# Optimization experiments

Measured on AMD Instinct MI355X. Metric: run time of the kernel, lower is better.

Reference implementation:

```python
import math
import jax, jax.numpy as jnp
from jax import lax

D_MODEL = 1024
BATCH = 32
SEQ = 256
DEPTH = 2
DEC_BATCH = 8
DEC_SEQ = 2048
PAST_LEN = 256

GRID_W = 64
HEAD_DIM = 64
N_HEADS_A = 8
N_KV_A = 2
N_HEADS_B = 8
N_KV_CACHE = N_KV_A + N_HEADS_B
WIN_R = 8
WIN_C = 16
Q_BLOCK = 128
ROPE_THETA = 10000.0
N_HEADS_C = 8
DK_C = 128
DV_C = 128
CONV_K = 3
CHUNK = 64
D_FF = 4 * D_MODEL
N_MOD = 6
EPS = 1e-6
ATTN_IN = (N_HEADS_A + 2 * N_KV_A + 3 * N_HEADS_B) * HEAD_DIM
ATTN_OUT = (N_HEADS_A + N_HEADS_B) * HEAD_DIM
DELTA_QKV = N_HEADS_C * (2 * DK_C + DV_C)
DELTA_OUT = N_HEADS_C * DV_C
DELTA_IN = DELTA_QKV + DELTA_OUT + 4 * N_HEADS_C


def split_last(x, sizes):
    offs, acc = [], 0
    for s in sizes[:-1]:
        acc += s
        offs.append(acc)
    return jnp.split(x, offs, axis=-1)


def rms_norm(x, g):
    xf = x.astype(jnp.float32)
    y = xf * lax.rsqrt(jnp.mean(xf * xf, axis=-1, keepdims=True) + EPS)
    return (y * g.astype(jnp.float32)).astype(x.dtype)


def l2_normalize(x):
    return x * lax.rsqrt(jnp.sum(x * x, axis=-1, keepdims=True) + EPS)


def modulation(cvec, w, b):
    m = jax.nn.silu(cvec) @ w + b
    return jnp.split(m[:, None, :], N_MOD, axis=-1)


def squared_relu_mlp(h, w1, w2):
    return jnp.square(jax.nn.relu(h @ w1)) @ w2


def axial_rope_tables(T, dtype):
    t = jnp.arange(T, dtype=jnp.int32)
    pos = jnp.stack([t // GRID_W, t % GRID_W], axis=-1).astype(jnp.float32)
    axis_dim = HEAD_DIM // 2
    inv_freq = 1.0 / (ROPE_THETA ** (jnp.arange(0, axis_dim, 2, dtype=jnp.float32) / axis_dim))
    ang = pos[:, :, None] * inv_freq
    return jnp.cos(ang).astype(dtype), jnp.sin(ang).astype(dtype)


def apply_axial_rope(x, cos, sin):
    B, T, H, _ = x.shape
    xs = x.reshape(B, T, H, 2, 2, HEAD_DIM // 4)
    x1, x2 = xs[..., 0, :], xs[..., 1, :]
    c = cos[None, :, None]
    s = sin[None, :, None]
    out = jnp.stack([x1 * c - x2 * s, x2 * c + x1 * s], axis=-2)
    return out.reshape(B, T, H, HEAD_DIM)


def blocked_attention(q, k, v):
    B, T = q.shape[:2]
    nb = T // Q_BLOCK
    qb = jnp.swapaxes(q.reshape(B, nb, Q_BLOCK, *q.shape[2:]), 0, 1)
    scale = HEAD_DIM ** -0.5

    def one_block(qi):
        s = jnp.einsum('bqkgd,bskd->bkgqs', qi, k).astype(jnp.float32) * scale
        p = jax.nn.softmax(s, axis=-1).astype(v.dtype)
        return jnp.einsum('bkgqs,bskd->bqkgd', p, v)

    o = lax.map(one_block, qb)
    return jnp.swapaxes(o, 0, 1).reshape(q.shape)


def neighbourhood_attention(q, k, v, k_ctx, v_ctx, rel_bias):
    B, T, H, hd = q.shape
    rows = T // GRID_W
    wr = min(WIN_R, rows)
    qg = q.reshape(B, rows, GRID_W, H, hd)
    kg = k.reshape(B, rows, GRID_W, H, hd)
    vg = v.reshape(B, rows, GRID_W, H, hd)
    cols = jnp.arange(GRID_W, dtype=jnp.int32)
    col_start = jnp.clip(cols - WIN_C // 2, 0, GRID_W - WIN_C)
    col_idx = col_start[:, None] + jnp.arange(WIN_C, dtype=jnp.int32)
    col_off = col_idx - cols[:, None] + (WIN_C - 1)
    n_loc = wr * WIN_C
    scale = hd ** -0.5

    def row_block(r):
        rs = jnp.clip(r - wr // 2, 0, rows - wr)
        kb = lax.dynamic_slice_in_dim(kg, rs, wr, axis=1)
        vb = lax.dynamic_slice_in_dim(vg, rs, wr, axis=1)
        kn = kb[:, :, col_idx]
        vn = vb[:, :, col_idx]
        qr = lax.dynamic_index_in_dim(qg, r, axis=1, keepdims=False)
        row_off = rs + jnp.arange(wr, dtype=jnp.int32) - r + (WIN_R - 1)
        bias = rel_bias[:, row_off][:, :, col_off].astype(jnp.float32)
        s_loc = jnp.einsum('bqhd,brqwhd->bhqrw', qr, kn).astype(jnp.float32) * scale
        s_loc = s_loc + jnp.transpose(bias, (0, 2, 1, 3))[None]
        s_ctx = jnp.einsum('bqhd,bphd->bhqp', qr, k_ctx).astype(jnp.float32) * scale
        s = jnp.concatenate([s_loc.reshape(B, H, GRID_W, n_loc), s_ctx], axis=-1)
        p = jax.nn.softmax(s, axis=-1).astype(v.dtype)
        p_loc = p[..., :n_loc].reshape(B, H, GRID_W, wr, WIN_C)
        p_ctx = p[..., n_loc:]
        return (jnp.einsum('bhqrw,brqwhd->bqhd', p_loc, vn)
                + jnp.einsum('bhqp,bphd->bqhd', p_ctx, v_ctx))

    out = lax.map(row_block, jnp.arange(rows, dtype=jnp.int32))
    return jnp.transpose(out, (1, 0, 2, 3, 4)).reshape(B, T, H, hd)


def attn_project(h, w_in, qn_a, kn_a, qn_b, kn_b):
    B, T, _ = h.shape
    sizes = tuple(n * HEAD_DIM for n in (N_HEADS_A, N_KV_A, N_KV_A, N_HEADS_B, N_HEADS_B, N_HEADS_B))
    parts = [p.reshape(B, T, -1, HEAD_DIM) for p in split_last(h @ w_in, sizes)]
    q_a, k_a, v_a, q_b, k_b, v_b = parts
    return (rms_norm(q_a, qn_a), rms_norm(k_a, kn_a), v_a,
            rms_norm(q_b, qn_b), rms_norm(k_b, kn_b), v_b)


def attn_mixer_context(h, w_in, qn_a, kn_a, qn_b, kn_b, w_out):
    B, T, _ = h.shape
    q_a, k_a, v_a, q_b, k_b, v_b = attn_project(h, w_in, qn_a, kn_a, qn_b, kn_b)
    o_a = blocked_attention(q_a.reshape(B, T, N_KV_A, N_HEADS_A // N_KV_A, HEAD_DIM), k_a, v_a)
    o_b = blocked_attention(q_b[:, :, :, None, :], k_b, v_b)
    o = jnp.concatenate([o_a.reshape(B, T, -1), o_b.reshape(B, T, -1)], axis=-1)
    return (o @ w_out, jnp.concatenate([k_a, k_b], axis=2), jnp.concatenate([v_a, v_b], axis=2))


def attn_mixer_latent(h, ctx_k, ctx_v, w_in, qn_a, kn_a, qn_b, kn_b, rel_bias, w_out):
    B, T, _ = h.shape
    q_a, k_a, v_a, q_b, k_b, v_b = attn_project(h, w_in, qn_a, kn_a, qn_b, kn_b)
    cos, sin = axial_rope_tables(T, h.dtype)
    q_a = apply_axial_rope(q_a, cos, sin)
    k_a = apply_axial_rope(k_a, cos, sin)
    k_all = jnp.concatenate([k_a, ctx_k[:, :, :N_KV_A]], axis=1)
    v_all = jnp.concatenate([v_a, ctx_v[:, :, :N_KV_A]], axis=1)
    o_a = blocked_attention(q_a.reshape(B, T, N_KV_A, N_HEADS_A // N_KV_A, HEAD_DIM), k_all, v_all)
    o_b = neighbourhood_attention(q_b, k_b, v_b, ctx_k[:, :, N_KV_A:], ctx_v[:, :, N_KV_A:], rel_bias)
    o = jnp.concatenate([o_a.reshape(B, T, -1), o_b.reshape(B, T, -1)], axis=-1)
    return o @ w_out


def centred_depthwise_conv(x, w):
    K = w.shape[0]
    return lax.conv_general_dilated(x, w.astype(x.dtype)[:, None, :], window_strides=(1,),
                                    padding=[((K - 1) // 2, K // 2)],
                                    dimension_numbers=('NWC', 'WIO', 'NWC'),
                                    feature_group_count=x.shape[-1])


def gated_delta_chunked(q, k, v, log_a, beta, s0):
    B, T, H, _ = q.shape
    DV = v.shape[-1]
    N = T // CHUNK

    def to_chunks(x):
        x = x.reshape(B, N, CHUNK, H, *x.shape[3:])
        return jnp.moveaxis(jnp.moveaxis(x, 1, 0), 3, 2)

    qc, kc, vc = to_chunks(q), to_chunks(k), to_chunks(v)
    bc = to_chunks(beta)
    g = jnp.cumsum(to_chunks(log_a), axis=-1)
    incl = jnp.tril(jnp.ones((CHUNK, CHUNK), dtype=bool))
    strict = jnp.tril(jnp.ones((CHUNK, CHUNK), dtype=bool), -1)
    diff = g[..., :, None] - g[..., None, :]
    decay = jnp.where(incl, jnp.exp(jnp.where(incl, diff, 0.0)), 0.0)
    kbeta = kc * bc[..., None]
    a_mat = jnp.where(strict, jnp.einsum('nbhid,nbhjd->nbhij', kbeta, kc) * decay, 0.0)
    m = a_mat + jnp.eye(CHUNK, dtype=a_mat.dtype)
    u = lax.linalg.triangular_solve(m, vc * bc[..., None], left_side=True, lower=True, unit_diagonal=True)
    w = lax.linalg.triangular_solve(m, kbeta * jnp.exp(g)[..., None], left_side=True, lower=True,
                                    unit_diagonal=True)

    def step(s, inp):
        qi, ki, ui, wi, gi, di = inp
        v_new = ui - jnp.einsum('bhck,bhkv->bhcv', wi, s)
        att = jnp.einsum('bhik,bhjk->bhij', qi, ki) * di
        o = (jnp.einsum('bhck,bhkv->bhcv', qi * jnp.exp(gi)[..., None], s)
             + jnp.einsum('bhij,bhjv->bhiv', att, v_new))
        g_last = gi[..., -1:]
        s = (s * jnp.exp(g_last)[..., None]
             + jnp.einsum('bhck,bhcv->bhkv', ki * jnp.exp(g_last - gi)[..., None], v_new))
        return s, o

    s_fin, o = lax.scan(step, s0, (qc, kc, u, w, g, decay))
    o = jnp.moveaxis(jnp.moveaxis(o, 2, 3), 0, 1).reshape(B, T, H, DV)
    return o, s_fin


def delta_project(h, w_in, conv_w, a_log, dt_bias):
    B, T, _ = h.shape
    qkv, z, ab = split_last(h @ w_in, (DELTA_QKV, DELTA_OUT, 4 * N_HEADS_C))
    qkv = jax.nn.silu(centred_depthwise_conv(qkv, conv_w))
    q, k, v = split_last(qkv, (N_HEADS_C * DK_C, N_HEADS_C * DK_C, N_HEADS_C * DV_C))
    q = l2_normalize(q.reshape(B, T, N_HEADS_C, DK_C).astype(jnp.float32)) * (DK_C ** -0.5)
    k = l2_normalize(k.reshape(B, T, N_HEADS_C, DK_C).astype(jnp.float32))
    v = v.reshape(B, T, N_HEADS_C, DV_C).astype(jnp.float32)
    ab = ab.astype(jnp.float32).reshape(B, T, 2, 2, N_HEADS_C)
    log_a = -jnp.exp(a_log.astype(jnp.float32)) * jax.nn.softplus(ab[:, :, 0] + dt_bias.astype(jnp.float32))
    beta = jax.nn.sigmoid(ab[:, :, 1])
    return q, k, v, z, log_a, beta


def bidirectional_delta(q, k, v, log_a, beta, s0_f, s0_b):
    flip = lambda t: jnp.flip(t, axis=1)
    o_f, s_f = gated_delta_chunked(q, k, v, log_a[:, :, 0], beta[:, :, 0], s0_f)
    o_b, s_b = gated_delta_chunked(flip(q), flip(k), flip(v), flip(log_a[:, :, 1]), flip(beta[:, :, 1]), s0_b)
    return o_f + flip(o_b), s_f, s_b


def delta_output(o, z, out_norm, w_out):
    B, T = o.shape[:2]
    zh = z.reshape(B, T, N_HEADS_C, DV_C)
    y = rms_norm(o.astype(z.dtype), out_norm) * jax.nn.silu(zh)
    return y.reshape(B, T, DELTA_OUT) @ w_out


def delta_mixer_context(h, w_in, conv_w, a_log, dt_bias, out_norm, w_out):
    q, k, v, z, log_a, beta = delta_project(h, w_in, conv_w, a_log, dt_bias)
# ... rest of the reference not shown
```

## Files before the change

### kernel.hip

```cpp
#include <hip/hip_runtime.h>
#include <hip/hip_cooperative_groups.h>
#include <cstdio>
namespace cg = cooperative_groups;

#define LAS __attribute__((address_space(3)))
#define DI __device__ __forceinline__
typedef unsigned short bf16_t;
typedef short bf16x8 __attribute__((ext_vector_type(8)));
typedef short s16x4 __attribute__((ext_vector_type(4)));
typedef float f32x2 __attribute__((ext_vector_type(2)));
typedef float f32x4 __attribute__((ext_vector_type(4)));
typedef float f32x16 __attribute__((ext_vector_type(16)));
typedef unsigned u32x2 __attribute__((ext_vector_type(2)));
typedef unsigned u32x4 __attribute__((ext_vector_type(4)));
typedef __bf16 nbf16x2 __attribute__((ext_vector_type(2)));

DI unsigned pk2(float a, float b) { f32x2 v = {a, b}; nbf16x2 r = __builtin_convertvector(v, nbf16x2); return __builtin_bit_cast(unsigned, r); }
DI float bf2f(unsigned short h) { return __builtin_bit_cast(float, (unsigned)h << 16); }
DI float bflo(unsigned w) { return __builtin_bit_cast(float, w << 16); }
DI float bfhi(unsigned w) { return __builtin_bit_cast(float, w & 0xffff0000u); }
DI float sigmoidf_(float x) { return __builtin_amdgcn_rcpf(1.0f + __expf(-x)); }
DI float siluf_(float x) { return x * __builtin_amdgcn_rcpf(1.0f + __expf(-x)); }
DI int opq(int x) { asm volatile("" : "+v"(x)); return x; }

constexpr int NTOK = 24576, NPR = 8192, DM = 1024;
constexpr int MODW = 6144;
constexpr size_t OUT_Y = 0, OUT_NEWK = 25165824, OUT_NEWV = OUT_NEWK + 5242880, OUT_NEWS = OUT_NEWV + 5242880;
constexpr size_t WS_MOD = 0;
constexpr size_t WS_WQKV1 = 1048576;
constexpr size_t WS_WZ1 = WS_WQKV1 + 3328ull * 1024 * 2;
constexpr size_t WS_WOUT1 = WS_WZ1 + 1024ull * 1024 * 2;
constexpr size_t WS_BIG = WS_WOUT1 + 1024ull * 1024 * 2;
constexpr size_t B_WIN0 = WS_BIG, B_WOUT0 = B_WIN0 + 2304ull * 1024 * 2, B_W1_0 = B_WOUT0 + 1024ull * 1024 * 2, B_W2_0 = B_W1_0 + 4096ull * 1024 * 2;
constexpr size_t B_H0 = B_W2_0 + 4096ull * 1024 * 2;
constexpr size_t B_Q = B_H0 + (size_t)NTOK * 1024 * 2;
constexpr size_t B_KS = B_Q + (size_t)NTOK * 1024 * 2;
constexpr size_t B_VTS = B_KS + 8ull * 2304 * 640 * 2;
constexpr size_t B_KP = B_VTS + 8ull * 2304 * 640 * 2;
constexpr size_t B_VTP = B_KP + 8192ull * 640 * 2;
constexpr size_t B_FF0 = B_Q;
constexpr size_t B_QKV1 = WS_BIG;
constexpr size_t B_AB = B_QKV1 + (size_t)NTOK * 3072 * 2;
constexpr size_t B_OF = B_AB + (size_t)NTOK * 32 * 4;
constexpr size_t B_OB = B_OF + (size_t)NTOK * 1024 * 2;
constexpr size_t B_H1 = B_OF;
constexpr size_t B_W1_1 = WS_BIG, B_W2_1 = B_W1_1 + 4096ull * 1024 * 2;
constexpr size_t B_H1B = B_W2_1 + 4096ull * 1024 * 2;
constexpr size_t B_Z = B_H1B + (size_t)NTOK * 1024 * 2;
constexpr size_t B_FF1 = B_Z;
constexpr size_t B_FFL0 = B_H0, B_FFL1 = B_H1B;
constexpr size_t B_PS = B_FFL0 + (size_t)NTOK * 4096 * 2;
constexpr size_t WS_NEED = B_PS + 8192ull * 1024 * 4;
static_assert(B_FFL1 + (size_t)NTOK * 4096 * 2 <= B_PS && B_OB + (size_t)NTOK * 1024 * 2 <= WS_NEED, "ws map (mlp)");
static_assert(B_VTP + 8192ull * 640 * 2 <= WS_NEED && B_FF0 + (size_t)NTOK * 2048 * 2 <= WS_NEED && B_FF1 + (size_t)NTOK * 2048 * 2 <= WS_NEED, "ws map");
static_assert(B_Z + (size_t)NTOK * 1024 * 2 <= B_AB, "z inside dead qkv region");
static_assert(WS_NEED <= 271868064ull, "ws budget");

constexpr int LDS_BYTES = 151552;

struct Params { const float* in[32]; float* out; unsigned char* ws; };

namespace pg8 {
constexpr int BM = 256, BK = 64, HALF = 128, HTB = HALF * BK * 2, STAGE_BYTES = 8 * HTB, NXCD = 8, WGM = 8;
DI int lds_byte(int r, int c) { const int st = (r >> 4) * 2 + (c >> 5), rr = r & 15, cc = c & 31, ob = rr * 64 + cc * 2; return st * 1024 + (ob ^ (((ob >> 9) & 1) << 5)); }
DI void stage_rc(int b, int& R, int& C) { const int st = b / 1024, sb = b % 1024, swz = sb ^ (((sb >> 9) & 1) << 5); R = (st >> 1) * 16 + swz / 64; C = (st & 1) * 32 + (swz % 64) / 2; }
struct Unit { int pm, pn, kofs, nt, mode; };
struct Gemm { const bf16_t* A; const bf16_t* Bt; int lda, ldb, M, N, K; };
struct StaticOrder {
    int nM, nN, nwg, G, c;
    DI void init(int M, int N, int G_, int c_) { nM = M / BM; nN = N / BM; nwg = nM * nN; G = G_; c = c_; }
    DI bool next(int i, Unit& u) const {
        const long L = (long)i * G + c; if (L >= nwg) return false;
        int wgid = (int)L; { const int q = nwg / NXCD, r = nwg % NXCD, xcd = wgid % NXCD, off = wgid / NXCD; wgid = (xcd < r ? xcd * (q + 1) : r * (q + 1) + (xcd - r) * q) + off; }
        const int nig = WGM * nN, gid = wgid / nig, fm = gid * WGM, gsz = (nM - fm) < WGM ? (nM - fm) : WGM;
        u.pm = fm + ((wgid % nig) % gsz); u.pn = (wgid % nig) / gsz; u.kofs = 0; u.nt = 0; u.mode = 0; return true;
    }
};

struct W2Order { int c, ntf;
    DI bool next(int i, Unit& u) const {
        const int x = c & 7, j = c >> 3;
        if (i == 0) { u.pm = 8 * x + (j >> 2); u.pn = j & 3; u.kofs = 0; u.nt = ntf; u.mode = 0; return true; }
        if (i == 1) { const int st = j >> 1; u.pm = 64 + 4 * x + (st >> 2); u.pn = st & 3; u.kofs = (j & 1) * (ntf * 32); u.nt = ntf / 2; u.mode = j & 1; return true; }
        return false; } };

template <class Epi, class Sched>
DI void gemm_phase(LAS unsigned char* lds, const Gemm g, const Sched& S, const Epi& E) {
    const int tid = opq(threadIdx.x), wid = __builtin_amdgcn_readfirstlane(tid >> 6), lane = tid & 63, wr = wid >> 2, wc = wid & 3, fr = lane & 15, fq = lane >> 4;
    const int K = g.K;
    unsigned voffA[2], voffB[2];
#pragma unroll
    for (int i = 0; i < 2; ++i) { int R, C; stage_rc(tid * 16 + i * 8192, R, C);
        voffA[i] = (unsigned)(R * g.lda + C) * 2u; voffB[i] = (unsigned)(R * g.ldb + C) * 2u; }
    const size_t kstep = (size_t)(BK * 2);
    const size_t hstepA = (size_t)HALF * g.lda * 2, hstepB = (size_t)HALF * g.ldb * 2;
    const size_t tstepA = 2 * hstepA, tstepB = 2 * hstepB;
    const unsigned ldsw = (unsigned)wid * 1024u;
    const int aoff = lds_byte(wr * 64 + fr, fq * 8), boff = lds_byte(wc * 32 + fr, fq * 8);
#define PG8_SA(b, h) (((b) * 2 + (h)) * HTB)
#define PG8_SB(b, h) ((4 + (b) * 2 + (h)) * HTB)
#define PG8_STAGE(bufoff, gbase, voff) do { _Pragma("unroll") for (int _i = 0; _i < 2; ++_i) \
        __builtin_amdgcn_global_load_lds((const unsigned*)((const char*)(gbase) + (voff)[_i]), (LAS unsigned*)(lds + (bufoff) + ldsw + _i * 8192), 16, 0, 0); } while (0)
#define PG8_LDA(dst, b, h) do { _Pragma("unroll") for (int m = 0; m < 4; ++m) _Pragma("unroll") for (int k = 0; k < 2; ++k) dst[m][k] = *(const LAS bf16x8*)(lds + PG8_SA(b, h) + aoff + m * 2048 + k * 1024); } while (0)
#define PG8_LDB(dst, b, h) do { _Pragma("unroll") for (int n = 0; n < 2; ++n) _Pragma("unroll") for (int k = 0; k < 2; ++k) dst[n][k] = *(const LAS bf16x8*)(lds + PG8_SB(b, h) + boff + n * 2048 + k * 1024); } while (0)
#define PG8_MMA(ai, bj, At, Bt) do { __builtin_amdgcn_s_setprio(1); _Pragma("unroll") for (int m = 0; m < 4; ++m) _Pragma("unroll") for (int n = 0; n < 2; ++n) _Pragma("unroll") for (int k = 0; k < 2; ++k) \
// ... 157 lines not shown
        const float* xin = inA ? ((u.pm < 32) ? inA + (size_t)row0 * DM : inB + (size_t)(row0 - NPR) * DM) : nullptr;
#pragma unroll
        for (int ai = 0; ai < 2; ++ai)
#pragma unroll
            for (int m = 0; m < 4; ++m) {
                const size_t ro = (size_t)(ai * 128 + m * 16) * DM + col0;
                bf16_t* xp = XB + (size_t)(row0 + ai * 128 + m * 16) * XBP + col0;
#pragma unroll
                for (int bj = 0; bj < 2; ++bj)
#pragma unroll
                    for (int n = 0; n < 2; ++n) {
                        if (u.mode == 0) {
                            f32x4 x;
                            if (xin) x = *(const f32x4*)(xin + ro + 32 * bj + 16 * n);
                            else { const u32x2 w = *(const u32x2*)(xp + 32 * bj + 16 * n); x = (f32x4){bflo(w.x), bfhi(w.x), bflo(w.y), bfhi(w.y)}; }
                            x = x + gv[bj][n] * acc[ai][bj][m][n];
                            u32x2 o; o.x = pk2(x.x, x.y); o.y = pk2(x.z, x.w);
                            *(u32x2*)(xp + 32 * bj + 16 * n) = o;
                        } else {
                            f32x4* pp = (f32x4*)(P + (size_t)(row0 - 16384) * DM + ro + 32 * bj + 16 * n);
                            f32x4 v = gv[bj][n] * acc[ai][bj][m][n];
                            if (accum) v = v + *pp;
                            *pp = v;
                        }
                    }
            }
    }
};

template <int ACT> struct EpiBf16 {
    bf16_t* O; int ldc;
    DI void operator()(const f32x4 (&acc)[2][2][4][2], const Unit& u, int wr, int wc, int fr, int fq) const {
        const int col0 = u.pn * 256 + wc * 64 + 4 * fq;
        const int row0 = u.pm * 256 + wr * 64 + fr;
#pragma unroll
        for (int ai = 0; ai < 2; ++ai)
#pragma unroll
            for (int m = 0; m < 4; ++m) {
                bf16_t* op = O + (size_t)(row0 + ai * 128 + m * 16) * ldc + col0;
#pragma unroll
                for (int bj = 0; bj < 2; ++bj)
#pragma unroll
                    for (int n = 0; n < 2; ++n) {
                        f32x4 v = acc[ai][bj][m][n];
                        if (ACT == 1) { v.x = fmaxf(v.x, 0.f); v.y = fmaxf(v.y, 0.f); v.z = fmaxf(v.z, 0.f); v.w = fmaxf(v.w, 0.f); v = v * v; }
                        u32x2 w; w.x = pk2(v.x, v.y); w.y = pk2(v.z, v.w);
                        *(u32x2*)(op + 32 * bj + 16 * n) = w;
                    }
            }
    }
};

struct EpiQKV1 {
    bf16_t* QKV; float* AB; bf16_t* ZL; int zp;
    DI void operator()(const f32x4 (&acc)[2][2][4][2], const Unit& u, int wr, int wc, int fr, int fq) const {
        const int row0 = u.pm * 256 + wr * 64 + fr;
        if (u.pn < 12) {
            const int col0 = u.pn * 256 + wc * 64 + 4 * fq;
#pragma unroll
            for (int ai = 0; ai < 2; ++ai)
#pragma unroll
                for (int m = 0; m < 4; ++m) {
                    bf16_t* op = QKV + (size_t)(row0 + ai * 128 + m * 16) * 3072 + col0;
#pragma unroll
                    for (int bj = 0; bj < 2; ++bj)
#pragma unroll
                        for (int n = 0; n < 2; ++n) {
                            const f32x4 v = acc[ai][bj][m][n];
                            u32x2 w; w.x = pk2(v.x, v.y); w.y = pk2(v.z, v.w);
                            *(u32x2*)(op + 32 * bj + 16 * n) = w;
                        }
                }
        } else if (u.pn > 12) {
            const int col0 = (u.pn - 13) * 256 + wc * 64 + 4 * fq;
#pragma unroll
            for (int ai = 0; ai < 2; ++ai)
#pragma unroll
                for (int m = 0; m < 4; ++m) {
                    bf16_t* op = ZL + (size_t)(row0 + ai * 128 + m * 16) * zp + col0;
#pragma unroll
                    for (int bj = 0; bj < 2; ++bj)
#pragma unroll
                        for (int n = 0; n < 2; ++n) {
                            const f32x4 v = acc[ai][bj][m][n];
                            u32x2 w; w.x = pk2(v.x, v.y); w.y = pk2(v.z, v.w);
                            *(u32x2*)(op + 32 * bj + 16 * n) = w;
                        }
                }
        } else if (wc == 0) {
#pragma unroll
            for (int ai = 0; ai < 2; ++ai)
#pragma unroll
                for (int m = 0; m < 4; ++m) {
                    float* op = AB + (size_t)(row0 + ai * 128 + m * 16) * 32 + 4 * fq;
#pragma unroll
                    for (int n = 0; n < 2; ++n) *(f32x4*)(op + 16 * n) = acc[ai][0][m][n];
                }
        }
    }
};

struct EpiQKV0 {
    bf16_t *Q, *KS, *VTS, *KP, *VTP; float *newk, *newv;
    const float *qna, *kna, *qnb, *knb;
    DI void operator()(const f32x4 (&acc)[2][2][4][2], const Unit& u, int wr, int wc, int fr, int fq) const {
        asm volatile("" : "+v"(fr), "+v"(fq));
        const int pn = u.pn; const bool prompt = u.pm < 32;
        int type, head; const float* gain = qna; bool rope = false;
        if (pn < 2) { type = 0; head = 4 * pn + wc; gain = qna; rope = true; }
        else if (pn == 2) { if (wc < 2) { type = 1; head = wc; gain = kna; rope = true; } else { type = 2; head = wc - 2; } }
        else if (pn < 5) { type = 0; head = 8 + 4 * (pn - 3) + wc; gain = qnb; }
        else if (pn < 7) { type = 1; head = 2 + 4 * (pn - 5) + wc; gain = knb; }
        else { type = 2; head = 2 + 4 * (pn - 7) + wc; }
        rope = rope && !prompt;
        float invf[4];
#pragma unroll
        for (int j = 0; j < 4; ++j) invf[j] = __builtin_amdgcn_exp2f(-(float)(4 * fq + j) * 0.83048202372184059f);
        const int row0 = u.pm * 256 + wr * 64 + fr;
#pragma unroll
        for (int ai = 0; ai < 2; ++ai)
#pragma unroll
            for (int m = 0; m < 4; ++m) {
                const int mg = row0 + ai * 128 + m * 16;
// ... 581 lines not shown
#pragma unroll
            for (int g = 0; g < 4; ++g) {
                const u32x2 vv = *(const LAS u32x2*)(VT + (32 * vb + r) * DP64 + (((4 * cb + g) ^ ((r >> 3) & 3) ^ ((vb & 1) << 2)) << 3) + 4 * hh);
                const float v4[4] = {bflo(vv.x), bfhi(vv.x), bflo(vv.y), bfhi(vv.y)};
#pragma unroll
                for (int j = 0; j < 4; ++j) {
                    const int c = 32 * cb + 8 * g + 4 * hh + j; const float eg = GT[128 + c];
                    rr[4 * g + j] = GT[64 + c] * (v4[j] - eg * ks[4 * g + j]);
                    O0[4 * g + j] = eg * qs[4 * g + j];
                }
            }
            store_tileT(RT, DP64, 32 * vb + r, 32 * cb, hh, rr, 1.0f);
        }
        __syncthreads();
        }
        {
            const f32x16 vn = mm64_tile(TM, RT, cb, vb, r, hh, zero16);
            f32x16 vs;
#pragma unroll
            for (int i = 0; i < 16; ++i) vs[i] = vn[i] * GT[192 + 32 * cb + crow_(i, hh)];
            store_tileT(VNT, DP64, 32 * vb + r, 32 * cb, hh, vn, 1.0f);
            store_tileT(VNST, DP64, 32 * vb + r, 32 * cb, hh, vs, 1.0f);
        }
        __syncthreads();
        {
            const f32x16 o = mm64_tile(ATT, VNT, cb, vb, r, hh, O0);
#pragma unroll
            for (int i = 0; i < 16; ++i) {
                const int c = 32 * cb + crow_(i, hh), t = dir ? t0 + 63 - c : t0 + c;
                OUT[(size_t)(m0 + t) * 1024 + h * 128 + 32 * vb + r] = (bf16_t)(pk2(o[i], 0.f) & 0xffffu);
            }
            const float egl = GT[256];
#pragma unroll
            for (int e = 0; e < 2; ++e) {
                f32x16 a = Sacc[e] * egl;
#pragma unroll
                for (int s2 = 0; s2 < 4; ++s2) {
                    const int row = 32 * kb + r, blk = (2 * s2 + hh) ^ ((row >> 3) & 7);
                    a = MFMA32(ldfrag(KNT, row, DP64, 8 * blk), ldfrag(VNST, 32 * (vb0 + e) + r, DP64, 16 * s2 + 8 * hh), a);
                }
                Sacc[e] = a;
            }
        }
        __syncthreads();
    }
    if (sfin) {
        const int lane = tid0 & 63, r = lane & 31, hh = lane >> 5, kb = w0 >> 1, vb0 = 2 * (w0 & 1);
#pragma unroll
        for (int e = 0; e < 2; ++e)
#pragma unroll
            for (int i = 0; i < 16; ++i) sfin[(size_t)(32 * kb + crow_(i, hh)) * 128 + 32 * (vb0 + e) + r] = Sacc[e][i];
    }
}
DI void delta_dispatch(LAS unsigned char* lds, int U, const bf16_t* QKV, const float* AB, const float* conv_w, const float* a_log, const float* dt_bias,
                       const float* state, float* news, bf16_t* OF, bf16_t* OB) {
    int b, h, dir, m0, T; const float* s0 = nullptr; float* sf = nullptr;
    if (U < 128) { b = U >> 4; h = (U >> 1) & 7; dir = U & 1; m0 = NPR + b * 2048; T = 2048; s0 = state + (size_t)((b * 2 + dir) * 8 + h) * 16384; }
    else { const int u = U - 128; b = u >> 4; h = (u >> 1) & 7; dir = u & 1; m0 = b * 256; T = 256; sf = news + (size_t)((b * 2 + dir) * 8 + h) * 16384; }
    const float Aexp = __expf(a_log[dir * 8 + h]), dtb = dt_bias[dir * 8 + h];
#ifdef DELTA_SEQ
    delta_unit(lds, QKV, AB, conv_w, Aexp, dtb, m0, T, h, dir, s0, sf, dir ? OB : OF);
#else
    delta_unit_chunked(lds, QKV, AB, conv_w, Aexp, dtb, m0, T, h, dir, s0, sf, dir ? OB : OF);
#endif
}

DI void y_phase(bf16_t* OF, const bf16_t* OB, const bf16_t* Z, int zp, const float* out_norm, int gw, int NGW, int lane) {
    for (int m = gw; m < NTOK; m += NGW) {
        const size_t off = (size_t)m * 1024 + 16 * lane;
        const u32x4 f0 = *(const u32x4*)(OF + off), f1 = *(const u32x4*)(OF + off + 8);
        const u32x4 b0 = *(const u32x4*)(OB + off), b1 = *(const u32x4*)(OB + off + 8);
        const size_t zoff = (size_t)m * zp + 16 * lane;
        const u32x4 z0 = *(const u32x4*)(Z + zoff), z1 = *(const u32x4*)(Z + zoff + 8);
        float o[16], z[16]; float ss = 0.f;
#pragma unroll
        for (int e = 0; e < 4; ++e) {
            o[2 * e] = bflo(f0[e]) + bflo(b0[e]); o[2 * e + 1] = bfhi(f0[e]) + bfhi(b0[e]);
            o[8 + 2 * e] = bflo(f1[e]) + bflo(b1[e]); o[8 + 2 * e + 1] = bfhi(f1[e]) + bfhi(b1[e]);
            z[2 * e] = bflo(z0[e]); z[2 * e + 1] = bfhi(z0[e]); z[8 + 2 * e] = bflo(z1[e]); z[8 + 2 * e + 1] = bfhi(z1[e]);
        }
#pragma unroll
        for (int e = 0; e < 16; ++e) ss += o[e] * o[e];
        ss += __shfl_xor(ss, 1); ss += __shfl_xor(ss, 2); ss += __shfl_xor(ss, 4);
        const float rstd = __builtin_amdgcn_rsqf(ss * (1.0f / 128.0f) + 1e-6f);
        const float* gn = out_norm + ((16 * lane) & 127);
        float y[16];
#pragma unroll
        for (int e = 0; e < 16; ++e) y[e] = o[e] * rstd * gn[e] * siluf_(z[e]);
        u32x4 w0, w1;
        w0.x = pk2(y[0], y[1]); w0.y = pk2(y[2], y[3]); w0.z = pk2(y[4], y[5]); w0.w = pk2(y[6], y[7]);
        w1.x = pk2(y[8], y[9]); w1.y = pk2(y[10], y[11]); w1.z = pk2(y[12], y[13]); w1.w = pk2(y[14], y[15]);
        *(u32x4*)(OF + off) = w0; *(u32x4*)(OF + off + 8) = w1;
    }
}

__global__ void __launch_bounds__(512, 2) fwd_megakernel(Params p) {
    extern __shared__ __attribute__((aligned(16))) unsigned char lds_raw[];
    LAS unsigned char* lds = (LAS unsigned char*)lds_raw;
    cg::grid_group grid = cg::this_grid();
    const int G = gridDim.x, bid = blockIdx.x, NGW = G * 8;
#define IDS() const int tid = opq(threadIdx.x), lane = tid & 63, wave = __builtin_amdgcn_readfirstlane(tid >> 6), gw = bid * 8 + wave; (void)gw; (void)lane; (void)tid
    unsigned char* ws = p.ws;
    float* mod = (float*)(ws + WS_MOD);
    float* Y = p.out + OUT_Y;
    bf16_t* XB = (bf16_t*)(p.out + OUT_Y) + 1024;
    bf16_t* WQKV1 = (bf16_t*)(ws + WS_WQKV1); bf16_t* WZ1 = (bf16_t*)(ws + WS_WZ1); bf16_t* WOUT1 = (bf16_t*)(ws + WS_WOUT1);
    bf16_t* WIN0 = (bf16_t*)(ws + B_WIN0); bf16_t* WOUT0 = (bf16_t*)(ws + B_WOUT0); bf16_t* W1_0 = (bf16_t*)(ws + B_W1_0); bf16_t* W2_0 = (bf16_t*)(ws + B_W2_0);
    bf16_t* H0 = (bf16_t*)(ws + B_H0); bf16_t* Qb = (bf16_t*)(ws + B_Q); bf16_t* KS = (bf16_t*)(ws + B_KS); bf16_t* VTS = (bf16_t*)(ws + B_VTS);
    bf16_t* KP = (bf16_t*)(ws + B_KP); bf16_t* VTP = (bf16_t*)(ws + B_VTP); bf16_t* FF0 = (bf16_t*)(ws + B_FF0);
    bf16_t* QKV1 = (bf16_t*)(ws + B_QKV1); float* AB = (float*)(ws + B_AB); bf16_t* OF = (bf16_t*)(ws + B_OF); bf16_t* OB = (bf16_t*)(ws + B_OB);
    bf16_t* H1 = (bf16_t*)(ws + B_H1); bf16_t* W1_1 = (bf16_t*)(ws + B_W1_1); bf16_t* W2_1 = (bf16_t*)(ws + B_W2_1); bf16_t* H1B = (bf16_t*)(ws + B_H1B);
    bf16_t* Zb = (bf16_t*)(ws + B_Z); bf16_t* FF1 = (bf16_t*)(ws + B_FF1);
    float* Pside = (float*)(ws + B_PS);
    bf16_t* HL = (bf16_t*)(p.out + OUT_Y);
    bf16_t* FFL0 = (bf16_t*)(ws + B_FFL0); bf16_t* FFL1 = (bf16_t*)(ws + B_FFL1);

// ... 76 lines not shown
    GSYNC();
    {
        pg8::Gemm g{H0, WIN0, 1024, 1024, NTOK, 2304, 1024}; pg8::StaticOrder S; S.init(NTOK, 2304, G, bid);
        EpiQKV0 E{Qb, KS, VTS, KP, VTP, p.out + OUT_NEWK, p.out + OUT_NEWV, p.in[11], p.in[12], p.in[13], p.in[14]};
        pg8::gemm_phase(lds, g, S, E);
        if (G == 256 && bid >= 96) {
            IDS();
            LAS float* scr = (LAS float*)(lds + wave * 8704);
            const int gw2 = (bid - 96) * 8 + wave, NGW2 = 160 * 8;
            transpose_matrix(p.in[16], 1024, 1024, WOUT0, scr, gw2, NGW2, lane);
            transpose_matrix(p.in[18], 1024, 4096, W1_0, scr, gw2, NGW2, lane);
            transpose_matrix(p.in[19], 4096, 1024, W2_0, scr, gw2, NGW2, lane);
            transpose_matrix(p.in[28], 1024, 1024, WOUT1, scr, gw2, NGW2, lane);
            const float* W = p.in[23]; const int nblk = 129, nitems = 16 * nblk;
            for (int it = gw2; it < nitems; it += NGW2) { const int kb = it / nblk, nb = it % nblk, n0 = nb * 32;
                if (n0 < 3072) transpose_item(W, 4128, kb * 64, n0, WQKV1, 1024, perm_row32(n0), scr, lane);
                else if (n0 < 4096) transpose_item(W, 4128, kb * 64, n0, WZ1, 1024, perm_row32(n0 - 3072), scr, lane);
                else transpose_item(W, 4128, kb * 64, n0, WQKV1, 1024, 3072, scr, lane); }
            u32x4* zp = (u32x4*)(WQKV1 + (size_t)3104 * 1024); const int nz = 224 * 1024 * 2 / 16;
            for (int i = (bid - 96) * 512 + tid; i < nz; i += 160 * 512) zp[i] = (u32x4){0u, 0u, 0u, 0u};
        }
    }
    GSYNC();
    { IDS();
      LAS float* sbias = (LAS float*)lds;
      for (int i = tid; i < 3720; i += 512) sbias[i] = p.in[15][i];
      __syncthreads();
      attention_phase(Qb, KS, VTS, KP, VTP, sbias, p.in[11], p.in[12], p.in[13], p.in[14], H0, gw, NGW, lane); }
#ifdef PROBE_ATTN
    GSYNC();
    { IDS(); attention_phase(Qb, KS, VTS, KP, VTP, (const LAS float*)lds, p.in[11], p.in[12], p.in[13], p.in[14], H0, gw, NGW, lane); }
#endif
    GSYNC();
    {
        pg8::Gemm g{H0, WOUT0, 1024, 1024, NTOK, 1024, 1024}; pg8::StaticOrder S; S.init(NTOK, 1024, G, bid);
        EpiRes E{p.in[0], p.in[1], XB, mod0 + 2048, nullptr, 0};
        pg8::gemm_phase(lds, g, S, E);
    }
    GSYNC();
    { IDS(); norm_phase(nullptr, nullptr, XB, p.in[17], mod0 + 3072, mod0 + 4096, HL, XBP, gw, NGW, lane); }
    GSYNC();
    {
        pg8::Gemm g{HL, W1_0, XBP, 1024, NTOK, 4096, 1024}; pg8::StaticOrder S; S.init(NTOK, 4096, G, bid);
        EpiBf16<1> E{FFL0, 4096};
        pg8::gemm_phase(lds, g, S, E);
    }
    GSYNC();
    W2_GEMM(FFL0, W2_0, mod0);
    GSYNC();
    { IDS(); norm_phase(nullptr, nullptr, XB, p.in[22], mod1 + 0, mod1 + 1024, H1, DM, gw, NGW, lane, (G == 256) ? Pside : nullptr); }
    GSYNC();
    {
        pg8::Gemm g{H1, WQKV1, 1024, 1024, NTOK, 4352, 1024}; pg8::StaticOrder S; S.init(NTOK, 4352, G, bid);
        EpiQKV1 E{QKV1, AB, HL, XBP};
        pg8::gemm_phase(lds, g, S, E);
    }
    GSYNC();
#ifdef PROBE_DELTA
    for (int rep = 0; rep < 2; ++rep)
#endif
    {
        float* news = p.out + OUT_NEWS;
#ifdef PROBE_DELTA
        if (rep) GSYNC();
#endif
        const bool bal = (G == 256);
        const int nun = bal ? (bid < 128 ? 1 : 4) : (640 - bid + G - 1) / G;
#pragma unroll 1
        for (int i = 0; i < nun; ++i) {
            const int U = bal ? (bid < 128 ? bid : 128 + (bid - 128) * 4 + i) : bid + i * G;
            delta_dispatch(lds, U, QKV1, AB, p.in[24], p.in[25], p.in[26], p.in[5], news, OF, OB);
        }
    }
    GSYNC();
    if (G != 256) {
        IDS();
        LAS float* scr = (LAS float*)(lds + wave * 8704);
        transpose_matrix(p.in[30], 1024, 4096, W1_1, scr, gw, NGW, lane);
        transpose_matrix(p.in[31], 4096, 1024, W2_1, scr, gw, NGW, lane);
    }
    { IDS(); y_phase(OF, OB, HL, XBP, p.in[27], gw, NGW, lane); }
    GSYNC();
    {
        pg8::Gemm g{OF, WOUT1, 1024, 1024, NTOK, 1024, 1024}; pg8::StaticOrder S; S.init(NTOK, 1024, G, bid);
        EpiRes E{nullptr, nullptr, XB, mod1 + 2048, nullptr, 0};
        pg8::gemm_phase(lds, g, S, E);
        if (G == 256 && bid >= 128) {
            IDS();
            LAS float* scr = (LAS float*)(lds + wave * 8704);
            const int gw2 = (bid - 128) * 8 + wave, NGW2 = 128 * 8;
            transpose_matrix(p.in[30], 1024, 4096, W1_1, scr, gw2, NGW2, lane);
            transpose_matrix(p.in[31], 4096, 1024, W2_1, scr, gw2, NGW2, lane);
        }
    }
    GSYNC();
    { IDS(); norm_phase(nullptr, nullptr, XB, p.in[29], mod1 + 3072, mod1 + 4096, HL, XBP, gw, NGW, lane); }
    GSYNC();
    {
        pg8::Gemm g{HL, W1_1, XBP, 1024, NTOK, 4096, 1024}; pg8::StaticOrder S; S.init(NTOK, 4096, G, bid);
        EpiBf16<1> E{FFL1, 4096};
        pg8::gemm_phase(lds, g, S, E);
    }
    GSYNC();
    W2_GEMM(FFL1, W2_1, mod1);
    {
        GSYNC();
        IDS();
        const bool fold = (G == 256);
// ... 38 lines not shown
```

Baseline: 2.230 ms.

## Split DeltaNet into parallel per-chunk prep phase and lean sequential scan

Moves the per-chunk DeltaNet work that does not depend on the recurrent state (depthwise conv, QK normalisation, the intra-chunk attention and the triangular inverse T matrix) into a new grid-wide phase run in parallel over all 3072 chunk-head units. The QKV1 GEMM epilogue now writes the boundary rows of each 64-token chunk to a halo buffer, so the prep units can apply the conv without reading neighbour rows that other units overwrite in place. The sequential scan then only reloads the precomputed T and attention matrices and does the state-dependent updates, with a prefetch of the next chunk. This shortens the serial critical path, at the cost of an extra grid sync, more global traffic for the T and attention intermediates, and extra halo stores in the GEMM epilogue.

```diff
diff --git a/kernel.hip b/kernel.hip
--- a/kernel.hip
+++ b/kernel.hip
@@ -50,7 +50,9 @@
 constexpr size_t B_FF1 = B_Z;
 constexpr size_t B_FFL0 = B_H0, B_FFL1 = B_H1B;
 constexpr size_t B_PS = B_FFL0 + (size_t)NTOK * 4096 * 2;
-constexpr size_t WS_NEED = B_PS + 8192ull * 1024 * 4;
+constexpr size_t B_HALO = B_OB + (size_t)NTOK * 1024 * 2;
+constexpr size_t WS_NEED = (B_PS + 8192ull * 1024 * 4 > B_HALO + 384ull * 2 * 3072 * 2) ? B_PS + 8192ull * 1024 * 4 : B_HALO + 384ull * 2 * 3072 * 2;
+static_assert(WS_NEED <= 271868064ull, "ws budget (halo)");
 static_assert(B_FFL1 + (size_t)NTOK * 4096 * 2 <= B_PS && B_OB + (size_t)NTOK * 1024 * 2 <= WS_NEED, "ws map (mlp)");
 static_assert(B_VTP + 8192ull * 640 * 2 <= WS_NEED && B_FF0 + (size_t)NTOK * 2048 * 2 <= WS_NEED && B_FF1 + (size_t)NTOK * 2048 * 2 <= WS_NEED, "ws map");
 static_assert(B_Z + (size_t)NTOK * 1024 * 2 <= B_AB, "z inside dead qkv region");
@@ -314,8 +316,9 @@
 };
 
 struct EpiQKV1 {
-    bf16_t* QKV; float* AB; bf16_t* ZL; int zp;
+    bf16_t* QKV; float* AB; bf16_t* ZL; int zp; bf16_t* HALO;
     DI void operator()(const f32x4 (&acc)[2][2][4][2], const Unit& u, int wr, int wc, int fr, int fq) const {
+        asm volatile("" : "+v"(fr), "+v"(fq));
         const int row0 = u.pm * 256 + wr * 64 + fr;
         if (u.pn < 12) {
             const int col0 = u.pn * 256 + wc * 64 + 4 * fq;
@@ -331,6 +334,8 @@
                             const f32x4 v = acc[ai][bj][m][n];
                             u32x2 w; w.x = pk2(v.x, v.y); w.y = pk2(v.z, v.w);
                             *(u32x2*)(op + 32 * bj + 16 * n) = w;
+                            if ((m == 0 && fr == 0) || (m == 3 && fr == 15))
+                                *(u32x2*)(HALO + ((size_t)((row0 + ai * 128 + m * 16) >> 6) * 2 + (m == 3 ? 1 : 0)) * 3072 + col0 + 32 * bj + 16 * n) = w;
                         }
                 }
         } else if (u.pn > 12) {
@@ -1018,6 +1023,293 @@
             for (int i = 0; i < 16; ++i) sfin[(size_t)(32 * kb + crow_(i, hh)) * 128 + 32 * (vb0 + e) + r] = Sacc[e][i];
     }
 }
+
+DI void delta_gates(LAS float* GT, const float* AB, int m0, int t0, int h, int dir, float Aexp, float dtb, int lane) {
+    const int t = dir ? t0 + 63 - lane : t0 + lane;
+    const float* ab = AB + (size_t)(m0 + t) * 32 + dir * 8 + h;
+    const float xa = ab[0] + dtb, xb = ab[16];
+    const float sp = xa > 20.f ? xa : log1pf(__expf(xa));
+    float g = -Aexp * sp;
+#pragma unroll
+    for (int off = 1; off < 64; off <<= 1) { const float tmp = __shfl_up(g, off); if (lane >= off) g += tmp; }
+    const float gl = __shfl(g, 63);
+    GT[lane] = g; GT[64 + lane] = sigmoidf_(xb); GT[128 + lane] = __expf(g); GT[192 + lane] = __expf(gl - g);
+    if (lane == 0) GT[256] = __expf(gl);
+}
+
+DI void delta_prep_unit(LAS unsigned char* lds, bf16_t* QKV, const bf16_t* HALO, const float* AB, const float* conv_w, const float* a_log, const float* dt_bias,
+                        int m0, int T, int t0, int h, bf16_t* OF, bf16_t* OB) {
+    const int tid = opq(threadIdx.x);
+    LAS bf16_t* QN = (LAS bf16_t*)(lds + DL_QN); LAS bf16_t* KN = (LAS bf16_t*)(lds + DL_KN);
+    LAS bf16_t* ATT = (LAS bf16_t*)(lds + DL_ATT); LAS bf16_t* TM = (LAS bf16_t*)(lds + DL_TM);
+    LAS float* GT = (LAS float*)(lds + DL_GATE);
+    LAS bf16_t* AL1 = (LAS bf16_t*)(lds + DL_AL1); LAS bf16_t* AL2 = (LAS bf16_t*)(lds + DL_AL2); LAS bf16_t* TDT = (LAS bf16_t*)(lds + DL_TDT); LAS bf16_t* P1T = (LAS bf16_t*)(lds + DL_P1T);
+    LAS bf16_t* T1 = (LAS bf16_t*)(lds + DL_T1); LAS bf16_t* T1T = (LAS bf16_t*)(lds + DL_T1T); LAS float* AD = (LAS float*)(lds + DL_AD);
+    LAS float* CW = (LAS float*)(lds + DL_CW);
+    for (int i = tid; i < 3 * 384; i += 512) { const int tap = i / 384, pc = i % 384; CW[i] = conv_w[tap * 3072 + (pc >> 7) * 1024 + h * 128 + (pc & 127)]; }
+    const int cg = tid & 15, tlo = t0 + 2 * (tid >> 4), chg = (m0 + t0) >> 6;
+    u32x4 xraw[3][4];
+#pragma unroll
+    for (int part = 0; part < 3; ++part)
+#pragma unroll
+        for (int k = 0; k < 4; ++k) {
+            const int tt = tlo - 1 + k; const int col = part * 1024 + h * 128 + cg * 8;
+            u32x4 v = {0u, 0u, 0u, 0u};
+            if (tt < t0) { if (t0 > 0) v = *(const u32x4*)(HALO + ((size_t)(chg - 1) * 2 + 1) * 3072 + col); }
+            else if (tt >= t0 + 64) { if (t0 + 64 < T) v = *(const u32x4*)(HALO + ((size_t)(chg + 1) * 2 + 0) * 3072 + col); }
+            else v = *(const u32x4*)(QKV + (size_t)(m0 + tt) * 3072 + col);
+            xraw[part][k] = v;
+        }
+    asm volatile("s_waitcnt vmcnt(0)" ::: "memory");
+    __syncthreads();
+    u32x4 pq[2], pkk[2];
+#pragma unroll
+    for (int pass = 0; pass < 2; ++pass) {
+        const int t = tlo + pass;
+        u32x4 pk[3];
+#pragma unroll
+        for (int part = 0; part < 3; ++part) {
+            const u32x4 xm = xraw[part][pass], x0 = xraw[part][pass + 1], xp = xraw[part][pass + 2];
+            float o[8]; float ss = 0.f;
+#pragma unroll
+            for (int e = 0; e < 4; ++e) {
+                const f32x2 w0 = *(const LAS f32x2*)(CW + part * 128 + cg * 8 + 2 * e), w1 = *(const LAS f32x2*)(CW + 384 + part * 128 + cg * 8 + 2 * e), w2 = *(const LAS f32x2*)(CW + 768 + part * 128 + cg * 8 + 2 * e);
+                const float a0 = w0.x * bflo(xm[e]) + w1.x * bflo(x0[e]) + w2.x * bflo(xp[e]);
+                const float a1 = w0.y * bfhi(xm[e]) + w1.y * bfhi(x0[e]) + w2.y * bfhi(xp[e]);
+                o[2 * e] = siluf_(a0); o[2 * e + 1] = siluf_(a1);
+                ss += o[2 * e] * o[2 * e] + o[2 * e + 1] * o[2 * e + 1];
+            }
+            float sc = 1.0f;
+            if (part < 2) {
+                ss += __shfl_xor(ss, 1); ss += __shfl_xor(ss, 2); ss += __shfl_xor(ss, 4); ss += __shfl_xor(ss, 8);
+                sc = __builtin_amdgcn_rsqf(ss + 1e-6f) * (part == 0 ? 0.08838834764831845f : 1.0f);
+            }
+            pk[part].x = pk2(o[0] * sc, o[1] * sc); pk[part].y = pk2(o[2] * sc, o[3] * sc); pk[part].z = pk2(o[4] * sc, o[5] * sc); pk[part].w = pk2(o[6] * sc, o[7] * sc);
+            *(u32x4*)(QKV + (size_t)(m0 + t) * 3072 + part * 1024 + h * 128 + cg * 8) = pk[part];
+        }
+        pq[pass] = pk[0]; pkk[pass] = pk[1];
+    }
+#pragma unroll 1
+    for (int dir = 0; dir < 2; ++dir) {
+        const int tid2 = opq(threadIdx.x), w = __builtin_amdgcn_readfirstlane(tid2 >> 6), lane = tid2 & 63, r = lane & 31, hh = lane >> 5;
+        const float Aexp = __expf(a_log[dir * 8 + h]), dtb = dt_bias[dir * 8 + h];
+#pragma unroll
+        for (int pass = 0; pass < 2; ++pass) {
+            const int loc = tlo + pass - t0, i = dir ? 63 - loc : loc;
+            *(LAS u32x4*)(QN + i * DP128 + cg * 8) = pq[pass];
+            *(LAS u32x4*)(KN + i * DP128 + cg * 8) = pkk[pass];
+        }
+        if (w == 0) delta_gates(GT, AB, m0, t0, h, dir, Aexp, dtb, lane);
+        for (int i = tid2; i < 64 * DP64 / 2; i += 512) { ((LAS unsigned*)TM)[i] = 0u; ((LAS unsigned*)TDT)[i] = 0u; }
+        __syncthreads();
+        {
+            const int mat = w >> 2, ib = (w >> 1) & 1, jb = w & 1;
+            f32x16 acc;
+#pragma unroll
+            for (int i = 0; i < 16; ++i) acc[i] = 0.f;
+            if (ib >= jb) {
+                const LAS bf16_t* X = mat ? QN : KN;
+#pragma unroll
+                for (int s = 0; s < 8; ++s) acc = MFMA32(ldfrag(X, 32 * ib + r, DP128, 16 * s + 8 * hh), ldfrag(KN, 32 * jb + r, DP128, 16 * s + 8 * hh), acc);
+            }
+            const int col = 32 * jb + r; const float gc = GT[col];
+#pragma unroll
+            for (int i = 0; i < 16; ++i) {
+                const int row = 32 * ib + crow_(i, hh);
+                const float dg = (row >= col) ? __expf(GT[row] - gc) : 0.f;
+                if (mat == 0) {
+                    const float a = (row > col) ? GT[64 + row] * acc[i] * dg : 0.f;
+                    const bool same16 = (row >> 4) == (col >> 4), same32 = (row >> 5) == (col >> 5);
+                    if (same16) AD[((row >> 4) * 16 + (row & 15)) * 20 + (col & 15)] = a;
+                    AL1[row * DP64 + col] = (bf16_t)(pk2((same32 && !same16) ? a : 0.f, 0.f) & 0xffffu);
+                    AL2[row * DP64 + col] = (bf16_t)(pk2(!same32 ? a : 0.f, 0.f) & 0xffffu);
+                } else {
+                    ATT[row * DP64 + col] = (bf16_t)(pk2((row >= col) ? acc[i] * dg : 0.f, 0.f) & 0xffffu);
+                }
+            }
+        }
+        __syncthreads();
+        if (w == 0) {
+            const int b = lane >> 4, c = lane & 15;
+            const LAS float* ad = AD + b * 16 * 20;
+            float X[16];
+#pragma unroll
+            for (int i = 0; i < 16; ++i) {
+                float x = (i == c) ? 1.f : 0.f;
+#pragma unroll
+                for (int j4 = 0; j4 < (i + 3) / 4; ++j4) {
+                    const f32x4 a = *(const LAS f32x4*)(ad + i * 20 + 4 * j4);
+                    if (4 * j4 + 0 < i) x -= a.x * X[4 * j4 + 0];
+                    if (4 * j4 + 1 < i) x -= a.y * X[4 * j4 + 1];
+                    if (4 * j4 + 2 < i) x -= a.z * X[4 * j4 + 2];
+                    if (4 * j4 + 3 < i) x -= a.w * X[4 * j4 + 3];
+                }
+                X[i] = x;
+            }
+#pragma unroll
+            for (int i = 0; i < 16; ++i) TM[(16 * b + i) * DP64 + 16 * b + c] = (bf16_t)(pk2(X[i], 0.f) & 0xffffu);
+#pragma unroll
+            for (int g = 0; g < 4; ++g) { u32x2 wv; wv.x = pk2(X[4 * g], X[4 * g + 1]); wv.y = pk2(X[4 * g + 2], X[4 * g + 3]);
+                *(LAS u32x2*)(TDT + (16 * b + c) * DP64 + 16 * b + 4 * g) = wv; }
+        }
+        __syncthreads();
+        const int ib5 = (w >> 1) & 1, jb5 = w & 1;
+        f32x16 zero16;
+#pragma unroll
+        for (int i = 0; i < 16; ++i) zero16[i] = 0.f;
+        if (w < 4) { const f32x16 p1 = mm64_tile(AL1, TDT, ib5, jb5, r, hh, zero16); store_tileT(P1T, DP64, 32 * jb5 + r, 32 * ib5, hh, p1, -1.0f); }
+        __syncthreads();
+        if (w < 4) {
+            f32x16 c0;
+#pragma unroll
+            for (int i = 0; i < 16; ++i) c0[i] = bf2f(TM[(32 * ib5 + crow_(i, hh)) * DP64 + 32 * jb5 + r]);
+            const f32x16 t1 = mm64_tile(TM, P1T, ib5, jb5, r, hh, c0);
+            store_tileR(T1, DP64, 32 * jb5 + r, 32 * ib5, hh, t1); store_tileT(T1T, DP64, 32 * jb5 + r, 32 * ib5, hh, t1, 1.0f);
+        }
+        __syncthreads();
+        if (w < 4) { const f32x16 p3 = mm64_tile(AL2, T1T, ib5, jb5, r, hh, zero16); store_tileT(P1T, DP64, 32 * jb5 + r, 32 * ib5, hh, p3, -1.0f); }
+        __syncthreads();
+        if (w < 4) {
+            f32x16 c0;
+#pragma unroll
+            for (int i = 0; i < 16; ++i) c0[i] = bf2f(T1[(32 * ib5 + crow_(i, hh)) * DP64 + 32 * jb5 + r]);
+            const f32x16 tt = mm64_tile(T1, P1T, ib5, jb5, r, hh, c0);
+            store_tileR(TM, DP64, 32 * jb5 + r, 32 * ib5, hh, tt);
+        }
+        __syncthreads();
+        {
+            bf16_t* OUTd = dir ? OB : OF;
+#pragma unroll
+            for (int k2 = 0; k2 < 2; ++k2) {
+                const int pc_ = tid2 + 512 * k2, row = pc_ >> 4, pc = pc_ & 15;
+                const LAS bf16_t* src = (pc < 8 ? TM : ATT) + row * DP64 + (pc & 7) * 8;
+                *(u32x4*)(OUTd + (size_t)(m0 + t0 + row) * 1024 + h * 128 + pc * 8) = *(const LAS u32x4*)src;
+            }
+        }
+        __syncthreads();
+    }
+}
+
+DI void delta_scan_unit(LAS unsigned char* lds, const bf16_t* QKV, const float* AB, float Aexp, float dtb,
+                        int m0, int T, int h, int dir, const float* s0, float* sfin, bf16_t* OUT) {
+    const int tid0 = opq(threadIdx.x), w0 = __builtin_amdgcn_readfirstlane(tid0 >> 6);
+    LAS bf16_t* QN = (LAS bf16_t*)(lds + DL_QN); LAS bf16_t* KN = (LAS bf16_t*)(lds + DL_KN); LAS bf16_t* KNT = (LAS bf16_t*)(lds + DL_KNT); LAS bf16_t* VT = (LAS bf16_t*)(lds + DL_VT);
+    LAS bf16_t* ST = (LAS bf16_t*)(lds + DL_ST); LAS bf16_t* ATT = (LAS bf16_t*)(lds + DL_ATT); LAS bf16_t* TM = (LAS bf16_t*)(lds + DL_TM); LAS bf16_t* RT = (LAS bf16_t*)(lds + DL_RT);
+    LAS float* GT = (LAS float*)(lds + DL_GATE);
+    LAS bf16_t* VNT = (LAS bf16_t*)(lds + DL_VNT); LAS bf16_t* VNST = (LAS bf16_t*)(lds + DL_VNST);
+    f32x16 Sacc[2];
+    {
+        const int lane = tid0 & 63, r = lane & 31, hh = lane >> 5, kb = w0 >> 1, vb0 = 2 * (w0 & 1);
+#pragma unroll
+        for (int e = 0; e < 2; ++e)
+#pragma unroll
+            for (int i = 0; i < 16; ++i) Sacc[e][i] = s0 ? s0[(size_t)(32 * kb + crow_(i, hh)) * 128 + 32 * (vb0 + e) + r] : 0.f;
+    }
+    const int nch = T / 64;
+    u32x4 pre[8];
+#define DSCAN_LOAD(T0) do { const int tlo_ = (T0) + 2 * (tid0 >> 4), cg_ = tid0 & 15; \
+        _Pragma("unroll") for (int pass = 0; pass < 2; ++pass) _Pragma("unroll") for (int part = 0; part < 3; ++part) \
+            pre[pass * 3 + part] = *(const u32x4*)(QKV + (size_t)(m0 + tlo_ + pass) * 3072 + part * 1024 + h * 128 + cg_ * 8); \
+        _Pragma("unroll") for (int k2 = 0; k2 < 2; ++k2) { const int pc_ = tid0 + 512 * k2; \
+            pre[6 + k2] = *(const u32x4*)(OUT + (size_t)(m0 + (T0) + (pc_ >> 4)) * 1024 + h * 128 + (pc_ & 15) * 8); } } while (0)
+    DSCAN_LOAD((dir ? nch - 1 : 0) * 64);
+#pragma unroll 1
+    for (int ci = 0; ci < nch; ++ci) {
+        const int tid = opq(threadIdx.x), w = __builtin_amdgcn_readfirstlane(tid >> 6), lane = tid & 63, r = lane & 31, hh = lane >> 5;
+        const int kb = w >> 1, vb0 = 2 * (w & 1);
+        const int t0 = (dir ? nch - 1 - ci : ci) * 64;
+        {
+            const int cg = tid & 15, tlo = t0 + 2 * (tid >> 4);
+#pragma unroll
+            for (int pass = 0; pass < 2; ++pass) {
+                const int loc = tlo + pass - t0, i = dir ? 63 - loc : loc;
+                *(LAS u32x4*)(QN + i * DP128 + cg * 8) = pre[pass * 3 + 0];
+                *(LAS u32x4*)(KN + i * DP128 + cg * 8) = pre[pass * 3 + 1];
+                const int ci_ = (((i >> 3) ^ (cg & 7)) << 3) + (i & 7);
+#pragma unroll
+                for (int e = 0; e < 4; ++e) {
+                    KNT[(cg * 8 + 2 * e) * DP64 + ci_] = (bf16_t)(pre[pass * 3 + 1][e] & 0xffffu); KNT[(cg * 8 + 2 * e + 1) * DP64 + ci_] = (bf16_t)(pre[pass * 3 + 1][e] >> 16);
+                    VT[(cg * 8 + 2 * e) * DP64 + ci_] = (bf16_t)(pre[pass * 3 + 2][e] & 0xffffu); VT[(cg * 8 + 2 * e + 1) * DP64 + ci_] = (bf16_t)(pre[pass * 3 + 2][e] >> 16);
+                }
+            }
+#pragma unroll
+            for (int k2 = 0; k2 < 2; ++k2) {
+                const int pc_ = tid + 512 * k2, row = pc_ >> 4, pc = pc_ & 15;
+                *(LAS u32x4*)((pc < 8 ? TM : ATT) + row * DP64 + (pc & 7) * 8) = pre[6 + k2];
+            }
+#pragma unroll
+            for (int e = 0; e < 2; ++e) store_tileT(ST, DP128, 32 * (vb0 + e) + r, 32 * kb, hh, Sacc[e], 1.0f);
+        }
+        if (w == 0) delta_gates(GT, AB, m0, t0, h, dir, Aexp, dtb, lane);
+        if (ci + 1 < nch) DSCAN_LOAD((dir ? nch - 2 - ci : ci + 1) * 64);
+        __syncthreads();
+        f32x16 zero16;
+#pragma unroll
+        for (int i = 0; i < 16; ++i) zero16[i] = 0.f;
+        const int cb = w >> 2, vb = w & 3;
+        f32x16 O0;
+        {
+            f32x16 ks = zero16, qs = zero16;
+#pragma unroll
+            for (int s = 0; s < 8; ++s) {
+                const bf16x8 sf = ldfrag(ST, 32 * vb + r, DP128, 16 * s + 8 * hh);
+                ks = MFMA32(ldfrag(KN, 32 * cb + r, DP128, 16 * s + 8 * hh), sf, ks);
+                qs = MFMA32(ldfrag(QN, 32 * cb + r, DP128, 16 * s + 8 * hh), sf, qs);
+            }
+            f32x16 rr;
+#pragma unroll
+            for (int g = 0; g < 4; ++g) {
+                const u32x2 vv = *(const LAS u32x2*)(VT + (32 * vb + r) * DP64 + (((4 * cb + g) ^ ((r >> 3) & 3) ^ ((vb & 1) << 2)) << 3) + 4 * hh);
+                const float v4[4] = {bflo(vv.x), bfhi(vv.x), bflo(vv.y), bfhi(vv.y)};
+#pragma unroll
+                for (int j = 0; j < 4; ++j) {
+                    const int c = 32 * cb + 8 * g + 4 * hh + j; const float eg = GT[128 + c];
+                    rr[4 * g + j] = GT[64 + c] * (v4[j] - eg * ks[4 * g + j]);
+                    O0[4 * g + j] = eg * qs[4 * g + j];
+                }
+            }
+            store_tileT(RT, DP64, 32 * vb + r, 32 * cb, hh, rr, 1.0f);
+        }
+        __syncthreads();
+        {
+            const f32x16 vn = mm64_tile(TM, RT, cb, vb, r, hh, zero16);
+            f32x16 vs;
+#pragma unroll
+            for (int i = 0; i < 16; ++i) vs[i] = vn[i] * GT[192 + 32 * cb + crow_(i, hh)];
+            store_tileT(VNT, DP64, 32 * vb + r, 32 * cb, hh, vn, 1.0f);
+            store_tileT(VNST, DP64, 32 * vb + r, 32 * cb, hh, vs, 1.0f);
+        }
+        __syncthreads();
+        {
+            const f32x16 o = mm64_tile(ATT, VNT, cb, vb, r, hh, O0);
+#pragma unroll
+            for (int i = 0; i < 16; ++i) {
+                const int c = 32 * cb + crow_(i, hh), t = dir ? t0 + 63 - c : t0 + c;
+                OUT[(size_t)(m0 + t) * 1024 + h * 128 + 32 * vb + r] = (bf16_t)(pk2(o[i], 0.f) & 0xffffu);
+            }
+            const float egl = GT[256];
+#pragma unroll
+            for (int e = 0; e < 2; ++e) {
+                f32x16 a = Sacc[e] * egl;
+#pragma unroll
+                for (int s2 = 0; s2 < 4; ++s2) {
+                    const int row = 32 * kb + r, blk = (2 * s2 + hh) ^ ((row >> 3) & 7);
+                    a = MFMA32(ldfrag(KNT, row, DP64, 8 * blk), ldfrag(VNST, 32 * (vb0 + e) + r, DP64, 16 * s2 + 8 * hh), a);
+                }
+                Sacc[e] = a;
+            }
+        }
+        __syncthreads();
+    }
+    if (sfin) {
+        const int lane = tid0 & 63, r = lane & 31, hh = lane >> 5, kb = w0 >> 1, vb0 = 2 * (w0 & 1);
+#pragma unroll
+        for (int e = 0; e < 2; ++e)
+#pragma unroll
+            for (int i = 0; i < 16; ++i) sfin[(size_t)(32 * kb + crow_(i, hh)) * 128 + 32 * (vb0 + e) + r] = Sacc[e][i];
+    }
+#undef DSCAN_LOAD
+}
 DI void delta_dispatch(LAS unsigned char* lds, int U, const bf16_t* QKV, const float* AB, const float* conv_w, const float* a_log, const float* dt_bias,
                        const float* state, float* news, bf16_t* OF, bf16_t* OB) {
     int b, h, dir, m0, T; const float* s0 = nullptr; float* sf = nullptr;
@@ -1027,7 +1319,7 @@
 #ifdef DELTA_SEQ
     delta_unit(lds, QKV, AB, conv_w, Aexp, dtb, m0, T, h, dir, s0, sf, dir ? OB : OF);
 #else
-    delta_unit_chunked(lds, QKV, AB, conv_w, Aexp, dtb, m0, T, h, dir, s0, sf, dir ? OB : OF);
+    delta_scan_unit(lds, QKV, AB, Aexp, dtb, m0, T, h, dir, s0, sf, dir ? OB : OF);
 #endif
 }
 
@@ -1210,8 +1502,17 @@
     GSYNC();
     {
         pg8::Gemm g{H1, WQKV1, 1024, 1024, NTOK, 4352, 1024}; pg8::StaticOrder S; S.init(NTOK, 4352, G, bid);
-        EpiQKV1 E{QKV1, AB, HL, XBP};
+        EpiQKV1 E{QKV1, AB, HL, XBP, (bf16_t*)(ws + B_HALO)};
         pg8::gemm_phase(lds, g, S, E);
+    }
+    GSYNC();
+    {
+#pragma unroll 1
+        for (int U = bid; U < 3072; U += G) {
+            const int ch = U >> 3, h = U & 7, mrow = ch * 64;
+            const int m0 = (mrow < NPR) ? (mrow & ~255) : NPR + ((mrow - NPR) & ~2047), T = (mrow < NPR) ? 256 : 2048;
+            delta_prep_unit(lds, QKV1, (const bf16_t*)(ws + B_HALO), AB, p.in[24], p.in[25], p.in[26], m0, T, mrow - m0, h, OF, OB);
+        }
     }
     GSYNC();
 #ifdef PROBE_DELTA
```

After: 2.226 ms. About the same (-0.2%).
